# Performance work log

Hardware: AMD Instinct MI355X
Metric: run time of the kernel (lower is better)

The kernel has to match this reference:

```python
"""Hybrid decoder block with parallel head groups (Hymba-style integration).

One layer: x -> x + W_out[ SSD_group(n) || ShortConv_group(n) ],  n = RMSNorm(x)
           h -> h + SwiGLU(RMSNorm(h)); output = RMSNorm_final(h).
Both head groups read the same normalised input through ONE combined input
projection whose columns are partitioned among the groups; their outputs are
concatenated over head groups and mixed by ONE output projection.

Inputs:  x (BATCH, SEQ, D_MODEL) float32, plus per-layer weights stacked over DEPTH.
Output:  (BATCH, SEQ, D_MODEL).
"""
import jax, jax.numpy as jnp
from jax import lax
import numpy as np

D_MODEL = 2048
BATCH = 4
SEQ = 4096
DEPTH = 1

D_SSM = D_MODEL
SSM_HEADDIM = 64
SSM_HEADS = D_SSM // SSM_HEADDIM
SSM_GROUPS = 8
SSM_STATE = 128
SSM_CONV = 4
CHUNK = 128
DT_MIN = 1e-3
DT_MAX = 1e-1
D_CONV = D_MODEL
SHORT_CONV = 3
D_MIX = D_SSM + D_CONV
D_FF = -(-(8 * D_MODEL) // (3 * 256)) * 256
EPS = 1e-5

D_XBC = D_SSM + 2 * SSM_GROUPS * SSM_STATE
OFF_Z = 0
OFF_XBC = OFF_Z + D_SSM
OFF_DT = OFF_XBC + D_XBC
OFF_CB = OFF_DT + SSM_HEADS
OFF_CC = OFF_CB + D_CONV
OFF_CX = OFF_CC + D_CONV
D_IN = OFF_CX + D_CONV


def _rmsnorm(x, g):
    xf = x.astype(jnp.float32)
    y = xf * lax.rsqrt(jnp.mean(xf * xf, axis=-1, keepdims=True) + EPS)
    return (y * g.astype(jnp.float32)).astype(x.dtype)


def _causal_dwconv(u, w):
    """Depthwise causal conv over positions. u (B,S,C), w (K,C): y_t = sum_k w[k] u_{t-K+1+k}."""
    K = w.shape[0]
    S = u.shape[1]
    up = jnp.pad(u, ((0, 0), (K - 1, 0), (0, 0)))
    y = up[:, K - 1:K - 1 + S] * w[K - 1]
    for k in range(K - 1):
        y = y + up[:, k:k + S] * w[k]
    return y


def _ssd_chunked(xh, dt, A, Bm, Cm):
    """Mamba-2 SSD: h_t = exp(dt_t A) h_{t-1} + dt_t x_t B_t^T,  y_t = C_t h_t.
    xh (b,S,H,P), dt (b,S,H) f32, A (H,) f32, Bm/Cm (b,S,G,N). Returns (b,S,H,P) f32."""
    b, S, H, P = xh.shape
    G, N = Bm.shape[2], Bm.shape[3]
    R = H // G
    nc = S // CHUNK
    f32 = jnp.float32
    X = (xh.astype(f32) * dt[..., None]).reshape(b, nc, CHUNK, G, R, P)
    dA = jnp.moveaxis((dt * A).reshape(b, nc, CHUNK, G, R), 2, -1)
    Bc = Bm.astype(f32).reshape(b, nc, CHUNK, G, N)
    Cc = Cm.astype(f32).reshape(b, nc, CHUNK, G, N)
    dA_cs = jnp.cumsum(dA, axis=-1)
    causal = jnp.tril(jnp.ones((CHUNK, CHUNK), dtype=bool))
    seg = dA_cs[..., :, None] - dA_cs[..., None, :]
    L = jnp.exp(jnp.where(causal, seg, -jnp.inf))
    CB = jnp.einsum('bclgn,bcsgn->bcgls', Cc, Bc)
    M = CB[:, :, :, None] * L
    y_diag = jnp.einsum('bcgrls,bcsgrp->bclgrp', M, X)
    decay_states = jnp.exp(dA_cs[..., -1:] - dA_cs)
    states = jnp.einsum('bclgn,bcgrl,bclgrp->bcgrpn', Bc, decay_states, X)
    chunk_decay = jnp.exp(dA_cs[..., -1])

    def step(h, inp):
        dec, st = inp
        return h * dec[..., None, None] + st, h

    h0 = jnp.zeros((b, G, R, P, N), f32)
    _, prev = lax.scan(step, h0, (jnp.moveaxis(chunk_decay, 1, 0), jnp.moveaxis(states, 1, 0)))
    prev = jnp.moveaxis(prev, 0, 1)
    y_off = jnp.einsum('bclgn,bcgrpn,bcgrl->bclgrp', Cc, prev, jnp.exp(dA_cs))
    return (y_diag + y_off).reshape(b, S, H, P)


def _ssd_group(z, xbc, dt_raw, conv_w, conv_b, dt_bias, A_log, Dskip, norm_g):
    b, S, _ = z.shape
    xbc = jax.nn.silu(_causal_dwconv(xbc, conv_w) + conv_b)
    xs = xbc[..., :D_SSM].reshape(b, S, SSM_HEADS, SSM_HEADDIM)
    Bm = xbc[..., D_SSM:D_SSM + SSM_GROUPS * SSM_STATE].reshape(b, S, SSM_GROUPS, SSM_STATE)
    Cm = xbc[..., D_SSM + SSM_GROUPS * SSM_STATE:].reshape(b, S, SSM_GROUPS, SSM_STATE)
    dt = jax.nn.softplus(dt_raw.astype(jnp.float32) + dt_bias.astype(jnp.float32))
    A = -jnp.exp(A_log.astype(jnp.float32))
    y = _ssd_chunked(xs, dt, A, Bm, Cm)
    y = y + Dskip.astype(jnp.float32)[:, None] * xs.astype(jnp.float32)
    y = y.reshape(b, S, D_SSM).astype(z.dtype)
    return _rmsnorm(y * jax.nn.silu(z), norm_g)


def _shortconv_group(gb, gc, u, conv_w):
    return gb * _causal_dwconv(gc * u, conv_w)


def setup_inputs(seed: int = 0) -> dict:
    key = jax.random.key(seed)
    ks = jax.random.split(key, 16)
    f32 = jnp.float32
    nrm = lambda k, shape, s: jax.random.normal(k, shape, f32) * s
    x = jax.random.normal(ks[0], (BATCH, SEQ, D_MODEL), f32)
    norm_mix_g = 1.0 + nrm(ks[1], (DEPTH, D_MODEL), 0.02)
    w_in = nrm(ks[2], (DEPTH, D_MODEL, D_IN), D_MODEL ** -0.5)
    ssm_conv_w = nrm(ks[3], (DEPTH, SSM_CONV, D_XBC), SSM_CONV ** -0.5)
    ssm_conv_b = nrm(ks[4], (DEPTH, D_XBC), 0.02)
    dt0 = jnp.exp(jax.random.uniform(ks[5], (DEPTH, SSM_HEADS), f32)
                  * (np.log(DT_MAX) - np.log(DT_MIN)) + np.log(DT_MIN))
    ssm_dt_bias = dt0 + jnp.log(-jnp.expm1(-dt0))
    ssm_A_log = jnp.log(jax.random.uniform(ks[6], (DEPTH, SSM_HEADS), f32, 1.0, 16.0))
    ssm_D = 1.0 + nrm(ks[7], (DEPTH, SSM_HEADS), 0.1)
    ssm_norm_g = 1.0 + nrm(ks[8], (DEPTH, D_SSM), 0.02)
    sc_conv_w = nrm(ks[9], (DEPTH, SHORT_CONV, D_CONV), SHORT_CONV ** -0.5)
    w_out = nrm(ks[10], (DEPTH, D_MIX, D_MODEL), D_MIX ** -0.5)
    norm_ffn_g = 1.0 + nrm(ks[11], (DEPTH, D_MODEL), 0.02)
    w_gate = nrm(ks[12], (DEPTH, D_MODEL, D_FF), D_MODEL ** -0.5)
    w_up = nrm(ks[13], (DEPTH, D_MODEL, D_FF), D_MODEL ** -0.5)
    w_down = nrm(ks[14], (DEPTH, D_FF, D_MODEL), D_FF ** -0.5)
    norm_final_g = 1.0 + nrm(ks[15], (D_MODEL,), 0.02)
    return {"x": x, "norm_mix_g": norm_mix_g, "w_in": w_in, "ssm_conv_w": ssm_conv_w,
            "ssm_conv_b": ssm_conv_b, "ssm_dt_bias": ssm_dt_bias, "ssm_A_log": ssm_A_log,
            "ssm_D": ssm_D, "ssm_norm_g": ssm_norm_g, "sc_conv_w": sc_conv_w, "w_out": w_out,
            "norm_ffn_g": norm_ffn_g, "w_gate": w_gate, "w_up": w_up, "w_down": w_down,
            "norm_final_g": norm_final_g}


def reference(x, norm_mix_g, w_in, ssm_conv_w, ssm_conv_b, ssm_dt_bias, ssm_A_log, ssm_D,
              ssm_norm_g, sc_conv_w, w_out, norm_ffn_g, w_gate, w_up, w_down, norm_final_g):
    h = x
    for l in range(DEPTH):
        n = _rmsnorm(h, norm_mix_g[l])
        proj = jnp.einsum('bsd,de->bse', n, w_in[l])
        y_ssm = _ssd_group(proj[..., OFF_Z:OFF_XBC], proj[..., OFF_XBC:OFF_DT],
                           proj[..., OFF_DT:OFF_CB], ssm_conv_w[l], ssm_conv_b[l],
                           ssm_dt_bias[l], ssm_A_log[l], ssm_D[l], ssm_norm_g[l])
        y_sc = _shortconv_group(proj[..., OFF_CB:OFF_CC], proj[..., OFF_CC:OFF_CX],
                                proj[..., OFF_CX:D_IN], sc_conv_w[l])
        y_mix = jnp.concatenate([y_ssm, y_sc], axis=-1)
        h = h + jnp.einsum('bse,ed->bsd', y_mix, w_out[l])
        n2 = _rmsnorm(h, norm_ffn_g[l])
        g = jnp.einsum('bsd,df->bsf', n2, w_gate[l])
        u = jnp.einsum('bsd,df->bsf', n2, w_up[l])
        h = h + jnp.einsum('bsf,fd->bsd', jax.nn.silu(g) * u, w_down[l])
    return _rmsnorm(h, norm_final_g)
```

## Files before the change

### kernel.hip

```cpp
#include <hip/hip_runtime.h>
#include <hip/hip_cooperative_groups.h>
#include <cstdio>
namespace cg = cooperative_groups;

#define LAS __attribute__((address_space(3)))
typedef unsigned short bf16_t;
typedef short bf16x8 __attribute__((ext_vector_type(8)));
typedef float f32x4 __attribute__((ext_vector_type(4)));
typedef unsigned u32x4 __attribute__((ext_vector_type(4)));
typedef unsigned u32x2 __attribute__((ext_vector_type(2)));

constexpr int M_ = 16384, D_ = 2048, DIN = 12320, NPROJ = 12288, DFF = 5632, DMIX = 4096, NGU = 11264;
constexpr int SEQ = 4096;
constexpr float EPS = 1e-5f;
constexpr int LDS_BYTES = 159744;
constexpr int XCD_BAR_WORDS_C = 3456;
#ifndef PROBE_PHASE
#define PROBE_PHASE -1
#endif
#define NREP(k) ((PROBE_PHASE == (k)) ? 1 + (p.ph_hi < 100) : 1)
constexpr int TAB_OFF = 131072;

constexpr size_t WS_PROJ = 0;
constexpr size_t WS_R = (size_t)M_ * NPROJ * 2;
constexpr size_t WS_XN = WS_R;
constexpr size_t WS_BTIN = WS_R + (size_t)M_ * D_ * 2;
constexpr size_t WS_YMIX = WS_R;
constexpr size_t WS_H1F = 0;
constexpr size_t WS_H1B = (size_t)M_ * D_ * 4;
constexpr size_t WS_HFF = WS_H1B + (size_t)M_ * D_ * 2;
constexpr size_t WS_SSQ3 = WS_HFF + (size_t)M_ * DFF * 2;
constexpr size_t WS_NEED = WS_R + (size_t)M_ * DMIX * 2;
constexpr size_t DO_BTOUT = 0;
constexpr size_t DO_BTGU = (size_t)D_ * DMIX * 2;
constexpr size_t DO_BTDN = DO_BTGU + (size_t)NGU * D_ * 2;
constexpr size_t DO_DT = DO_BTDN + (size_t)D_ * DFF * 2;
constexpr size_t DO_SSQ1 = DO_DT + (size_t)M_ * 32 * 4;
constexpr size_t DO_SSQ2 = DO_SSQ1 + (size_t)M_ * 32 * 4;
constexpr size_t DO_XBAR = (size_t)M_ * D_ * 4 - 16384;
static_assert(DO_SSQ2 + (size_t)M_ * 32 * 4 <= DO_XBAR && XCD_BAR_WORDS_C * 4 <= 16384, "d_out scratch");

static_assert(WS_SSQ3 + (size_t)M_ * 32 * 4 <= WS_R, "ws overlay");

struct Params {
    const float* x; const float* norm_mix_g; const float* w_in; const float* ssm_conv_w; const float* ssm_conv_b;
    const float* ssm_dt_bias; const float* ssm_A_log; const float* ssm_D; const float* ssm_norm_g; const float* sc_conv_w;
    const float* w_out; const float* norm_ffn_g; const float* w_gate; const float* w_up; const float* w_down; const float* norm_final_g;
    float* out; unsigned char* ws; int ph_lo, ph_hi;
};

typedef float f32x2_t __attribute__((ext_vector_type(2)));
typedef __bf16 bf16x2_t __attribute__((ext_vector_type(2)));
__device__ __forceinline__ unsigned cvt_pk_bf16(float lo, float hi) { const f32x2_t v = {lo, hi}; return __builtin_bit_cast(unsigned, __builtin_convertvector(v, bf16x2_t)); }
__device__ __forceinline__ float bflo(unsigned u) { return __uint_as_float(u << 16); }
__device__ __forceinline__ float bfhi(unsigned u) { return __uint_as_float(u & 0xffff0000u); }
__device__ __forceinline__ int lane_id() { int l; asm volatile("v_mbcnt_lo_u32_b32 %0, -1, 0\n\tv_mbcnt_hi_u32_b32 %0, -1, %0" : "=v"(l)); return l; }
__device__ __forceinline__ float silu_f(float v) { return v * __builtin_amdgcn_rcpf(1.0f + __expf(-v)); }

__device__ __forceinline__ size_t ssq_idx(int row, int part) { return ((size_t)(row >> 5) * 32 + part) * 32 + (row & 31); }

namespace pg8 {
constexpr int BM = 256, BK = 64, HALF = 128, HTB = HALF * BK * 2, STAGE_BYTES = 8 * HTB, NXCD = 8, WGM = 8;
__device__ __forceinline__ int lds_byte(int r, int c) { const int st = (r >> 4) * 2 + (c >> 5), rr = r & 15, cc = c & 31, ob = rr * 64 + cc * 2; return st * 1024 + (ob ^ (((ob >> 9) & 1) << 5)); }
__device__ __forceinline__ void stage_rc(int b, int& R, int& C) { const int st = b / 1024, sb = b % 1024, swz = sb ^ (((sb >> 9) & 1) << 5); R = (st >> 1) * 16 + swz / 64; C = (st & 1) * 32 + (swz % 64) / 2; }
__device__ __forceinline__ int perm32(int rho) { const int n = rho >> 4, i = rho & 15; return 8 * (i >> 2) + 4 * n + (i & 3); }
struct Unit { int pm, pn; };
struct Gemm { const bf16_t* A; const bf16_t* Bt; int M, N, K; };
struct StaticOrder {
    int nM, nN, nwg, G, c;
    __device__ void init(int M, int N, int G_, int c_) { nM = M / BM; nN = N / BM; nwg = nM * nN; G = G_; c = c_; }
    __device__ bool next(int i, Unit& u) const {
        const long L = (long)i * G + c; if (L >= nwg) return false;
        int wgid = (int)L; { const int q = nwg / NXCD, r = nwg % NXCD, xcd = wgid % NXCD, off = wgid / NXCD; wgid = (xcd < r ? xcd * (q + 1) : r * (q + 1) + (xcd - r) * q) + off; }
        const int nig = WGM * nN, gid = wgid / nig, fm = gid * WGM, gsz = (nM - fm) < WGM ? (nM - fm) : WGM;
        u.pm = fm + ((wgid % nig) % gsz); u.pn = (wgid % nig) / gsz; return true;
    }
};
template <class Epi>
__device__ __forceinline__ void gemm_phase(LAS unsigned char* lds, const Gemm g, const StaticOrder& S, const Epi& E, int wv) {
    const int wid = wv, lane = lane_id(), tid = wid * 64 + lane, wr = wid >> 2, wc = wid & 3, fr = lane & 15, fq = lane >> 4;
    const int K = g.K, nt = K / BK;
    unsigned voffA[2], voffB[2];
#pragma unroll
    for (int i = 0; i < 2; ++i) { int R, C; stage_rc(tid * 16 + i * 8192, R, C); const int Rb = (R & ~31) + perm32(R & 31);
        voffA[i] = (unsigned)(R * K + C) * 2u; voffB[i] = (unsigned)(Rb * K + C) * 2u; }
    const size_t kstep = (size_t)(BK * 2);
    const size_t hstep = (size_t)HALF * K * 2;
    const size_t tstep = 2 * hstep;
    const unsigned ldsw = (unsigned)wid * 1024u;
    const int aoff = lds_byte(wr * 64 + fr, fq * 8), boff = lds_byte(wc * 32 + fr, fq * 8);
#define PG8_SA(b, h) (((b) * 2 + (h)) * HTB)
#define PG8_SB(b, h) ((4 + (b) * 2 + (h)) * HTB)
#define PG8_STAGE(bufoff, gbase, voff) do { _Pragma("unroll") for (int _i = 0; _i < 2; ++_i) \
        __builtin_amdgcn_global_load_lds((const unsigned*)((const char*)(gbase) + (voff)[_i]), (LAS unsigned*)(lds + (bufoff) + ldsw + _i * 8192), 16, 0, 0); } while (0)
#define PG8_LDA(dst, b, h) do { _Pragma("unroll") for (int m = 0; m < 4; ++m) _Pragma("unroll") for (int k = 0; k < 2; ++k) dst[m][k] = *(const LAS bf16x8*)(lds + PG8_SA(b, h) + aoff + m * 2048 + k * 1024); } while (0)
#define PG8_LDB(dst, b, h) do { _Pragma("unroll") for (int n = 0; n < 2; ++n) _Pragma("unroll") for (int k = 0; k < 2; ++k) dst[n][k] = *(const LAS bf16x8*)(lds + PG8_SB(b, h) + boff + n * 2048 + k * 1024); } while (0)
#define PG8_MMA(ai, bj, At, Bt) do { __builtin_amdgcn_s_setprio(1); _Pragma("unroll") for (int m = 0; m < 4; ++m) _Pragma("unroll") for (int n = 0; n < 2; ++n) _Pragma("unroll") for (int k = 0; k < 2; ++k) \
        acc[ai][bj][m][n] = __builtin_amdgcn_mfma_f32_16x16x32_bf16(Bt[n][k], At[m][k], acc[ai][bj][m][n], 0, 0, 0); __builtin_amdgcn_s_setprio(0); } while (0)
#define PG8_WAIT_V(n) asm volatile("s_waitcnt vmcnt(" #n ")" ::: "memory")
#define PG8_WAIT_L(n) asm volatile("s_waitcnt lgkmcnt(" #n ")" ::: "memory")
#define PG8_BAR __builtin_amdgcn_s_barrier()
#define PG8_SCHED __builtin_amdgcn_sched_barrier(0)
    Unit cur, nxt; int ui = 0;
    if (!S.next(0, cur)) return;
    f32x4 acc[2][2][4][2];
#pragma unroll
    for (int a = 0; a < 2; ++a)
#pragma unroll
        for (int b = 0; b < 2; ++b)
#pragma unroll
            for (int m = 0; m < 4; ++m)
#pragma unroll
                for (int n = 0; n < 2; ++n) acc[a][b][m][n] = (f32x4){0.f, 0.f, 0.f, 0.f};
    bf16x8 At[4][2], B0[2][2], B1[2][2];
    const char* cA = (const char*)g.A + (size_t)cur.pm * tstep; const char* cB = (const char*)g.Bt + (size_t)cur.pn * tstep;
    if constexpr (Epi::HAS_TAB) {
        Unit uu; for (int i = 0; i < 27 && S.next(i, uu); ++i) E.prep(uu, (LAS float*)(lds + TAB_OFF + i * 1024), tid);
    }
    PG8_STAGE(PG8_SB(0, 0), cB, voffB); PG8_STAGE(PG8_SB(0, 1), cB + hstep, voffB); PG8_STAGE(PG8_SA(0, 0), cA, voffA); PG8_STAGE(PG8_SA(0, 1), cA + hstep, voffA);
    if (wr == 1) PG8_BAR;
    PG8_WAIT_V(2); PG8_BAR;
    PG8_STAGE(PG8_SB(1, 0), cB + kstep, voffB); PG8_STAGE(PG8_SA(1, 0), cA + kstep, voffA); PG8_STAGE(PG8_SB(1, 1), cB + hstep + kstep, voffB);
    PG8_WAIT_V(6); PG8_BAR;
// ... 210 lines not shown
        if (more) { dn = tile_decode(p, un); tile_load(dn, tid, vn, scn); }
        tile_finish(t, d, tid, v, sc);
        if (!more) break;
        d = dn; u = un;
#pragma unroll
        for (int i = 0; i < 4; ++i) { v[i] = vn[i]; sc[i] = scn[i]; }
    }
}
__device__ void phase0(const Params& p, LAS unsigned char* lds, int wv) {
    const int lane = lane_id(), wave = wv, tid = wv * 64 + lane, G = gridDim.x;
    LAS float* t = (LAS float*)lds;
    bf16_t* bt_in = (bf16_t*)(p.ws + WS_BTIN);
    bf16_t* xn = (bf16_t*)(p.ws + WS_XN);
    for (int row = blockIdx.x * 8 + wave; row < M_; row += G * 8) {
        const f32x4* xr = (const f32x4*)(p.x + (size_t)row * D_);
        f32x4 v[8]; float ss = 0.f;
#pragma unroll
        for (int i = 0; i < 8; ++i) { v[i] = xr[lane + 64 * i]; ss += (v[i][0] * v[i][0] + v[i][1] * v[i][1]) + (v[i][2] * v[i][2] + v[i][3] * v[i][3]); }
#pragma unroll
        for (int o = 32; o >= 1; o >>= 1) ss += __shfl_xor(ss, o);
        const float rstd = rsqrtf(ss * (1.0f / 2048.0f) + EPS);
#pragma unroll
        for (int i = 0; i < 8; ++i) { const f32x4 g4 = ((const f32x4*)p.norm_mix_g)[lane + 64 * i];
            u32x2 w; w.x = cvt_pk_bf16(v[i][0] * rstd * g4[0], v[i][1] * rstd * g4[1]); w.y = cvt_pk_bf16(v[i][2] * rstd * g4[2], v[i][3] * rstd * g4[3]);
            *(u32x2*)(xn + (size_t)row * D_ + 4 * (lane + 64 * i)) = w; }
    }
    __syncthreads();
    conv_tiles(p, lds, 0, 16 * 193, blockIdx.x, G, tid);
}
__device__ void wconv_units(const Params& p, LAS unsigned char* lds, int first, int stride, int wv) {
    const int tid = wv * 64 + lane_id();
    __syncthreads();
    conv_tiles(p, lds, 16 * 193, 16 * 193 + 32 * 32 + 16 * 176 + 44 * 32, first, stride, tid);
}

__device__ void dt_units(const Params& p, LAS unsigned char* lds, int wv) {
    const int lane = lane_id(), w = wv, tid = wv * 64 + lane, fr = lane & 15, fq = lane >> 4;
    const bf16_t* xn = (const bf16_t*)(p.ws + WS_XN);
    const bf16_t* bt = (const bf16_t*)(p.ws + WS_BTIN) + (size_t)NPROJ * D_;
    float* dt = (float*)((unsigned char*)p.out + DO_DT);
    LAS float* red = (LAS float*)lds;
    for (int rb = blockIdx.x; rb < M_ / 64; rb += gridDim.x) {
        const int row0 = rb * 64;
        f32x4 acc[4][2];
#pragma unroll
        for (int m = 0; m < 4; ++m)
#pragma unroll
            for (int n = 0; n < 2; ++n) acc[m][n] = (f32x4){0.f, 0.f, 0.f, 0.f};
#pragma unroll 4
        for (int ks = 0; ks < 8; ++ks) {
            const int kb = w * 256 + ks * 32 + fq * 8;
            bf16x8 a[4], b[2];
#pragma unroll
            for (int m = 0; m < 4; ++m) a[m] = *(const bf16x8*)(xn + (size_t)(row0 + 16 * m + fr) * D_ + kb);
#pragma unroll
            for (int n = 0; n < 2; ++n) b[n] = *(const bf16x8*)(bt + (size_t)(16 * n + fr) * D_ + kb);
#pragma unroll
            for (int m = 0; m < 4; ++m)
#pragma unroll
                for (int n = 0; n < 2; ++n) acc[m][n] = __builtin_amdgcn_mfma_f32_16x16x32_bf16(a[m], b[n], acc[m][n], 0, 0, 0);
        }
#pragma unroll
        for (int m = 0; m < 4; ++m)
#pragma unroll
            for (int n = 0; n < 2; ++n)
#pragma unroll
                for (int j = 0; j < 4; ++j) red[w * 2048 + (16 * m + 4 * fq + j) * 32 + 16 * n + fr] = acc[m][n][j];
        __syncthreads();
        {
            const int idx = tid * 4, r = idx >> 5, c = idx & 31;
            f32x4 s = (f32x4){0.f, 0.f, 0.f, 0.f};
#pragma unroll
            for (int ww = 0; ww < 8; ++ww) s += *(LAS const f32x4*)(red + ww * 2048 + idx);
            const f32x4 bias = *(const f32x4*)(p.ssm_dt_bias + c);
            f32x4 o;
#pragma unroll
            for (int j = 0; j < 4; ++j) { const float v = s[j] + bias[j]; o[j] = v > 20.f ? v : log1pf(expf(v)); }
            *(f32x4*)(dt + (size_t)(row0 + r) * 32 + c) = o;
        }
        __syncthreads();
    }
}

__device__ void bc_conv_phase(const Params& p, LAS unsigned char* lds, int wv) {
    const int tid = wv * 64 + lane_id(), cv = tid & 7, run = tid >> 3;
    bf16_t* proj = (bf16_t*)(p.ws + WS_PROJ);
    LAS u32x4* stash = (LAS u32x4*)lds;
    for (int sq = blockIdx.x; sq < 4 * 32; sq += gridDim.x) {
        const int b = sq >> 5, slab = sq & 31;
        const int xcol = 2048 + slab * 64 + cv * 8;
        float wk[4][8], bs[8];
#pragma unroll
        for (int k = 0; k < 4; ++k) { const f32x4 a = *(const f32x4*)(p.ssm_conv_w + k * 4096 + xcol), c = *(const f32x4*)(p.ssm_conv_w + k * 4096 + xcol + 4);
#pragma unroll
            for (int j = 0; j < 4; ++j) { wk[k][j] = a[j]; wk[k][4 + j] = c[j]; } }
        { const f32x4 a = *(const f32x4*)(p.ssm_conv_b + xcol), c = *(const f32x4*)(p.ssm_conv_b + xcol + 4);
#pragma unroll
          for (int j = 0; j < 4; ++j) { bs[j] = a[j]; bs[4 + j] = c[j]; } }
        __syncthreads();
#pragma unroll 1
        for (int tile = 0; tile < 8; ++tile) {
            bf16_t* base = proj + (size_t)(b * SEQ + tile * 512 + run * 8) * NPROJ + 2048 + xcol;
            u32x4 raw[11];
#pragma unroll
            for (int r = 0; r < 11; ++r) {
                const int row = run * 8 + r - 3;
                if (row >= 0) raw[r] = *(const u32x4*)(base + (long)(r - 3) * NPROJ);
                else raw[r] = (tile == 0) ? (u32x4){0u, 0u, 0u, 0u} : stash[(row + 3) * 8 + cv];
            }
            u32x4 ov[8];
#pragma unroll
            for (int j = 0; j < 8; ++j) {
                float o[8];
#pragma unroll
                for (int q = 0; q < 4; ++q) {
                    const unsigned x0 = raw[j][q], x1 = raw[j + 1][q], x2 = raw[j + 2][q], x3 = raw[j + 3][q];
                    o[2 * q] = silu_f(bs[2 * q] + wk[0][2 * q] * bflo(x0) + wk[1][2 * q] * bflo(x1) + wk[2][2 * q] * bflo(x2) + wk[3][2 * q] * bflo(x3));
                    o[2 * q + 1] = silu_f(bs[2 * q + 1] + wk[0][2 * q + 1] * bfhi(x0) + wk[1][2 * q + 1] * bfhi(x1) + wk[2][2 * q + 1] * bfhi(x2) + wk[3][2 * q + 1] * bfhi(x3));
                }
                ov[j].x = cvt_pk_bf16(o[0], o[1]); ov[j].y = cvt_pk_bf16(o[2], o[3]); ov[j].z = cvt_pk_bf16(o[4], o[5]); ov[j].w = cvt_pk_bf16(o[6], o[7]);
            }
            asm volatile("s_waitcnt vmcnt(0) lgkmcnt(0)" ::: "memory");
            __syncthreads();
            if (run == 63) { stash[0 * 8 + cv] = raw[8]; stash[1 * 8 + cv] = raw[9]; stash[2 * 8 + cv] = raw[10]; }
#pragma unroll
            for (int j = 0; j < 8; ++j) *(u32x4*)(base + (long)j * NPROJ) = ov[j];
            __syncthreads();
        }
    }
}

constexpr int SROW = 272;
constexpr int L_CM = 0, L_BM = 34816, L_BDT = 69632, L_XT = 104448, L_HB = 121856  , L_CS = 156672, L_DT = 157184, L_CW = 157696  ;
__device__ __forceinline__ int swz_off(int row, int kblk) { return row * SROW + ((kblk ^ ((row >> 3) & 7)) << 4); }
__device__ __forceinline__ void ssd_load(u32x4 (&raw)[5], const bf16_t* base, bool first, int l0) {
#pragma unroll
    for (int r = 0; r < 5; ++r) raw[r] = (first && (l0 + r - 3) < 0) ? (u32x4){0u, 0u, 0u, 0u} : *(const u32x4*)(base + (long)(r - 3) * NPROJ);
}
template <int GI>
__device__ __forceinline__ void ssd_conv(LAS unsigned char* lds, const u32x4 (&raw)[5], int cv, int l0, float sa, float sb) {
    LAS const f32x4* cw = (LAS const f32x4*)(lds + L_CW) + cv * 10;
    float o0[8], o1[8];
#pragma unroll
    for (int hq = 0; hq < 2; ++hq) {
        const f32x4 w0 = cw[0 + hq], w1 = cw[2 + hq], w2 = cw[4 + hq], w3 = cw[6 + hq], bs = cw[8 + hq];
#pragma unroll
        for (int e2 = 0; e2 < 2; ++e2) {
            const int q = hq * 2 + e2;
            const unsigned x0 = raw[0][q], x1 = raw[1][q], x2 = raw[2][q], x3 = raw[3][q], x4 = raw[4][q];
            const int ea = e2 * 2, eb = e2 * 2 + 1;
            const float va = bs[ea] + w0[ea] * bflo(x0) + w1[ea] * bflo(x1) + w2[ea] * bflo(x2) + w3[ea] * bflo(x3);
            const float vb = bs[eb] + w0[eb] * bfhi(x0) + w1[eb] * bfhi(x1) + w2[eb] * bfhi(x2) + w3[eb] * bfhi(x3);
            const float ua = bs[ea] + w0[ea] * bflo(x1) + w1[ea] * bflo(x2) + w2[ea] * bflo(x3) + w3[ea] * bflo(x4);
            const float ub = bs[eb] + w0[eb] * bfhi(x1) + w1[eb] * bfhi(x2) + w2[eb] * bfhi(x3) + w3[eb] * bfhi(x4);
            o0[2 * q] = silu_f(va); o0[2 * q + 1] = silu_f(vb); o1[2 * q] = silu_f(ua); o1[2 * q + 1] = silu_f(ub);
        }
    }
    if (GI == 0) {
#pragma unroll
        for (int e = 0; e < 8; ++e) { const int prow = cv * 8 + e;
            *(LAS unsigned*)(lds + L_XT + swz_off(prow, l0 >> 3) + (l0 & 7) * 2) = cvt_pk_bf16(o0[e] * sa, o1[e] * sb); }
    } else {
        u32x4 w0; w0.x = cvt_pk_bf16(o0[0], o0[1]); w0.y = cvt_pk_bf16(o0[2], o0[3]); w0.z = cvt_pk_bf16(o0[4], o0[5]); w0.w = cvt_pk_bf16(o0[6], o0[7]);
        u32x4 w1; w1.x = cvt_pk_bf16(o1[0], o1[1]); w1.y = cvt_pk_bf16(o1[2], o1[3]); w1.z = cvt_pk_bf16(o1[4], o1[5]); w1.w = cvt_pk_bf16(o1[6], o1[7]);
        const int nb = ((GI - 1) & 1) * 64 + cv * 8;
        if (GI < 3) {
            *(LAS u32x4*)(lds + L_BM + l0 * SROW + nb * 2) = w0; *(LAS u32x4*)(lds + L_BM + (l0 + 1) * SROW + nb * 2) = w1;
#pragma unroll
            for (int e = 0; e < 8; ++e) { const int nrow = nb + e;
                *(LAS unsigned*)(lds + L_BDT + swz_off(nrow, l0 >> 3) + (l0 & 7) * 2) = cvt_pk_bf16(o0[e] * sa, o1[e] * sb); }
        } else {
            *(LAS u32x4*)(lds + L_CM + l0 * SROW + nb * 2) = w0; *(LAS u32x4*)(lds + L_CM + (l0 + 1) * SROW + nb * 2) = w1;
        }
    }
}
template <int GI>
__device__ __forceinline__ void ssd_put(LAS unsigned char* lds, const u32x4 (&rw)[2], int cv, int l0, float sa, float sb) {
    const int nb = ((GI - 1) & 1) * 64 + cv * 8;
    if (GI < 3) {
        *(LAS u32x4*)(lds + L_BM + l0 * SROW + nb * 2) = rw[0]; *(LAS u32x4*)(lds + L_BM + (l0 + 1) * SROW + nb * 2) = rw[1];
#pragma unroll
        for (int q = 0; q < 4; ++q) {
            *(LAS unsigned*)(lds + L_BDT + swz_off(nb + 2 * q, l0 >> 3) + (l0 & 7) * 2) = cvt_pk_bf16(bflo(rw[0][q]) * sa, bflo(rw[1][q]) * sb);
            *(LAS unsigned*)(lds + L_BDT + swz_off(nb + 2 * q + 1, l0 >> 3) + (l0 & 7) * 2) = cvt_pk_bf16(bfhi(rw[0][q]) * sa, bfhi(rw[1][q]) * sb);
        }
    } else {
        *(LAS u32x4*)(lds + L_CM + l0 * SROW + nb * 2) = rw[0]; *(LAS u32x4*)(lds + L_CM + (l0 + 1) * SROW + nb * 2) = rw[1];
    }
}
__device__ void ssd_unit(const Params& p, LAS unsigned char* lds, int b, int h, int wv) {
    const int lane = lane_id(), w = wv, tid = wv * 64 + lane, fr = lane & 15, fq = lane >> 4;
    const int g = h >> 2;
    const bf16_t* proj = (const bf16_t*)(p.ws + WS_PROJ);
    const float* dtg = (const float*)((const unsigned char*)p.out + DO_DT);
    bf16_t* ymix = (bf16_t*)(p.ws + WS_YMIX);
    float* ssq1 = (float*)((unsigned char*)p.out + DO_SSQ1);
    LAS float* CSv = (LAS float*)(lds + L_CS);
    LAS float* DTv = (LAS float*)(lds + L_DT);
    LAS float* CW = (LAS float*)(lds + L_CW);
    const float Aneg = -__expf(p.ssm_A_log[h]);
    const float Dh = p.ssm_D[h];
    for (int idx = tid; idx < 320; idx += 512) {
        const int e = idx & 7, k = (idx >> 3) % 5, cvi = idx / 40;
        const int xcol = h * 64 + cvi * 8 + e;
        CW[idx] = (k < 4) ? p.ssm_conv_w[k * 4096 + xcol] : p.ssm_conv_b[xcol];
    }
    for (int idx = tid; idx < 64 * 17; idx += 512) *(LAS u32x4*)(lds + L_HB + idx * 16) = (u32x4){0u, 0u, 0u, 0u};
    f32x4 Hacc[4];
#pragma unroll
    for (int pt = 0; pt < 4; ++pt) Hacc[pt] = (f32x4){0.f, 0.f, 0.f, 0.f};
    __syncthreads();
    const int cv = lane & 7;
    const int l0 = 16 * w + 2 * (lane >> 3);
    const int srcl = (w & 3) * 16 + 2 * (lane >> 3);
    u32x4 r0[5], r1[2], r2[2], r3[2], r4[2];
    const bf16_t* pbase = proj + (size_t)(b * SEQ + l0) * NPROJ + 2048 + cv * 8;
    const int xc0 = h * 64, xc1 = 2048 + g * 128, xc2 = xc1 + 64, xc3 = 3072 + g * 128, xc4 = xc3 + 64;
    ssd_load(r0, pbase + xc0, true, l0);
    r1[0] = *(const u32x4*)(pbase + xc1); r1[1] = *(const u32x4*)(pbase + xc1 + NPROJ); r2[0] = *(const u32x4*)(pbase + xc2); r2[1] = *(const u32x4*)(pbase + xc2 + NPROJ);
    r3[0] = *(const u32x4*)(pbase + xc3); r3[1] = *(const u32x4*)(pbase + xc3 + NPROJ); r4[0] = *(const u32x4*)(pbase + xc4); r4[1] = *(const u32x4*)(pbase + xc4 + NPROJ);
    float dt0n = dtg[(size_t)(b * SEQ + lane) * 32 + h], dt1n = dtg[(size_t)(b * SEQ + 64 + lane) * 32 + h];
    for (int c = 0; c < 32; ++c) {
        const int row0 = b * SEQ + c * 128;
        const float dt0 = dt0n, dt1 = dt1n;
        float a0 = dt0 * Aneg, a1 = dt1 * Aneg;
#pragma unroll
        for (int o = 1; o < 64; o <<= 1) { const float t0 = __shfl_up(a0, o), t1 = __shfl_up(a1, o); if (lane >= o) { a0 += t0; a1 += t1; } }
        a1 += __shfl(a0, 63);
        const float cs_end = __shfl(a1, 63);
        if (w == 0) { CSv[lane] = a0; CSv[64 + lane] = a1; DTv[lane] = dt0; DTv[64 + lane] = dt1; }
        const float csv = (w >= 4) ? a1 : a0, dtv = (w >= 4) ? dt1 : dt0;
        const float cs_l0 = __shfl(csv, srcl), cs_l1 = __shfl(csv, srcl + 1), dt_l0 = __shfl(dtv, srcl), dt_l1 = __shfl(dtv, srcl + 1);
        const float dec0 = __expf(cs_end - cs_l0), dec1 = __expf(cs_end - cs_l1);
        ssd_conv<0>(lds, r0, cv, l0, dt_l0, dt_l1);
        ssd_put<1>(lds, r1, cv, l0, dec0, dec1); ssd_put<2>(lds, r2, cv, l0, dec0, dec1);
        ssd_put<3>(lds, r3, cv, l0, 0.f, 0.f);   ssd_put<4>(lds, r4, cv, l0, 0.f, 0.f);
        __builtin_amdgcn_sched_barrier(0);
        if (c + 1 < 32) {
            const bf16_t* cb = pbase + (size_t)(c + 1) * 128 * NPROJ;
            ssd_load(r0, cb + xc0, false, l0);
            r1[0] = *(const u32x4*)(cb + xc1); r1[1] = *(const u32x4*)(cb + xc1 + NPROJ); r2[0] = *(const u32x4*)(cb + xc2); r2[1] = *(const u32x4*)(cb + xc2 + NPROJ);
            r3[0] = *(const u32x4*)(cb + xc3); r3[1] = *(const u32x4*)(cb + xc3 + NPROJ); r4[0] = *(const u32x4*)(cb + xc4); r4[1] = *(const u32x4*)(cb + xc4 + NPROJ);
            dt0n = dtg[(size_t)(row0 + 128 + lane) * 32 + h]; dt1n = dtg[(size_t)(row0 + 192 + lane) * 32 + h];
        }
        __builtin_amdgcn_sched_barrier(0);
        u32x2 zr[4];
#pragma unroll
        for (int pt = 0; pt < 4; ++pt) zr[pt] = *(const u32x2*)(proj + (size_t)(row0 + 16 * w + fr) * NPROJ + h * 64 + 16 * pt + 4 * fq);
        asm volatile("s_waitcnt lgkmcnt(0)" ::: "memory"); __builtin_amdgcn_s_barrier(); asm volatile("" ::: "memory");
        const int lrow = 16 * w + fr;
        const int hb_cur = L_HB + (c & 1) * 17408, hb_nxt = L_HB + ((c + 1) & 1) * 17408;
        bf16x8 cf[4];
#pragma unroll
        for (int ks = 0; ks < 4; ++ks) cf[ks] = *(LAS const bf16x8*)(lds + L_CM + lrow * SROW + (32 * ks + 8 * fq) * 2);
        const float cs_l = CSv[lrow], dt_l = DTv[lrow];
        asm volatile("" ::: "memory");
        const int dd = fr - 4 * fq; const float ddiag = Dh / dt_l;
        f32x4 y[4];
        { const float el = __expf(cs_l);
#pragma unroll
          for (int pt = 0; pt < 4; ++pt) { f32x4 a = (f32x4){0.f, 0.f, 0.f, 0.f};
#pragma unroll
            for (int ks = 0; ks < 4; ++ks) { const bf16x8 hf = *(LAS const bf16x8*)(lds + hb_cur + (16 * pt + fr) * SROW + (32 * ks + 8 * fq) * 2);
                a = __builtin_amdgcn_mfma_f32_16x16x32_bf16(hf, cf[ks], a, 0, 0, 0); }
            y[pt] = a * el; } }
#pragma unroll
        for (int j = 0; j < 8; ++j) {
            if (j <= w) {
                f32x4 gacc = (f32x4){0.f, 0.f, 0.f, 0.f};
#pragma unroll
                for (int ks = 0; ks < 4; ++ks) { const bf16x8 bf = *(LAS const bf16x8*)(lds + L_BM + (16 * j + fr) * SROW + (32 * ks + 8 * fq) * 2);
                    gacc = __builtin_amdgcn_mfma_f32_16x16x32_bf16(bf, cf[ks], gacc, 0, 0, 0); }
                const f32x4 css = *(LAS const f32x4*)(CSv + 16 * j + 4 * fq);
                float mv[4];
#pragma unroll
                for (int i = 0; i < 4; ++i) { float v = gacc[i] * __expf(cs_l - css[i]);
                    if (j == w) { v = (i <= dd) ? v : 0.f; if (i == dd) v += ddiag; }
                    mv[i] = v; }
                u32x2 wv2; wv2.x = cvt_pk_bf16(mv[0], mv[1]); wv2.y = cvt_pk_bf16(mv[2], mv[3]);
                *(LAS u32x2*)(lds + L_CM + lrow * SROW + (16 * j + 4 * fq) * 2) = wv2;
            } else if (j == w + 1 && (w & 1) == 0) {
                *(LAS u32x2*)(lds + L_CM + lrow * SROW + (16 * j + 4 * fq) * 2) = (u32x2){0u, 0u};
            }
        }
        asm volatile("" ::: "memory");
        { const float de = __expf(cs_end);
#pragma unroll
          for (int pt = 0; pt < 4; ++pt) Hacc[pt] *= de; }
        const int nks2 = (w >> 1) + 1;
#pragma unroll
        for (int ks = 0; ks < 4; ++ks) {
            bf16x8 xf[4];
#pragma unroll
            for (int pt = 0; pt < 4; ++pt) xf[pt] = *(LAS const bf16x8*)(lds + L_XT + swz_off(16 * pt + fr, 4 * ks + fq));
            if (ks < nks2) { const bf16x8 mf = *(LAS const bf16x8*)(lds + L_CM + lrow * SROW + (32 * ks + 8 * fq) * 2);
#pragma unroll
                for (int pt = 0; pt < 4; ++pt) y[pt] = __builtin_amdgcn_mfma_f32_16x16x32_bf16(xf[pt], mf, y[pt], 0, 0, 0); }
            const bf16x8 bdf = *(LAS const bf16x8*)(lds + L_BDT + swz_off(16 * w + fr, 4 * ks + fq));
#pragma unroll
            for (int pt = 0; pt < 4; ++pt) Hacc[pt] = __builtin_amdgcn_mfma_f32_16x16x32_bf16(bdf, xf[pt], Hacc[pt], 0, 0, 0);
        }
#pragma unroll
        for (int pt = 0; pt < 4; ++pt) { u32x2 wv2; wv2.x = cvt_pk_bf16(Hacc[pt][0], Hacc[pt][1]); wv2.y = cvt_pk_bf16(Hacc[pt][2], Hacc[pt][3]);
            *(LAS u32x2*)(lds + hb_nxt + (16 * pt + fr) * SROW + (16 * w + 4 * fq) * 2) = wv2; }
        { float ss = 0.f; const size_t orow = (size_t)(row0 + lrow);
#pragma unroll
          for (int pt = 0; pt < 4; ++pt) {
            const float z0 = bflo(zr[pt].x), z1 = bfhi(zr[pt].x), z2 = bflo(zr[pt].y), z3 = bfhi(zr[pt].y);
            const float v0 = y[pt][0] * silu_f(z0), v1 = y[pt][1] * silu_f(z1), v2 = y[pt][2] * silu_f(z2), v3 = y[pt][3] * silu_f(z3);
            ss += (v0 * v0 + v1 * v1) + (v2 * v2 + v3 * v3);
            u32x2 wv; wv.x = cvt_pk_bf16(v0, v1); wv.y = cvt_pk_bf16(v2, v3);
            *(u32x2*)(ymix + orow * DMIX + h * 64 + 16 * pt + 4 * fq) = wv; }
          ss += __shfl_xor(ss, 16); ss += __shfl_xor(ss, 32);
          if (fq == 0) ssq1[ssq_idx((int)orow, h)] = ss; }
        asm volatile("s_waitcnt lgkmcnt(0)" ::: "memory"); __builtin_amdgcn_s_barrier(); asm volatile("" ::: "memory");
    }
}
__device__ void sc_unit(const Params& p, int unit, int wv) {
    const int tid = wv * 64 + lane_id(), cvx = tid & 255, th = tid >> 8;
    const bf16_t* proj = (const bf16_t*)(p.ws + WS_PROJ);
    bf16_t* ymix = (bf16_t*)(p.ws + WS_YMIX);
    const int t0 = unit * 64 + th * 32, c0 = cvx * 8;
    float w0[8], w1[8], w2[8];
    { const f32x4* a = (const f32x4*)(p.sc_conv_w + c0); const f32x4* bq = (const f32x4*)(p.sc_conv_w + 2048 + c0); const f32x4* cq = (const f32x4*)(p.sc_conv_w + 4096 + c0);
#pragma unroll
      for (int q = 0; q < 2; ++q) { const f32x4 x0 = a[q], x1 = bq[q], x2 = cq[q];
#pragma unroll
        for (int j = 0; j < 4; ++j) { w0[q * 4 + j] = x0[j]; w1[q * 4 + j] = x1[j]; w2[q * 4 + j] = x2[j]; } } }
    float pm1[8], pm2[8];
#pragma unroll
    for (int e = 0; e < 8; ++e) { pm1[e] = 0.f; pm2[e] = 0.f; }
    if ((t0 & (SEQ - 1)) != 0) {
        const bf16_t* r2 = proj + (size_t)(t0 - 2) * NPROJ, * r1 = proj + (size_t)(t0 - 1) * NPROJ;
        const u32x4 c2 = *(const u32x4*)(r2 + 8192 + c0), x2 = *(const u32x4*)(r2 + 10240 + c0), c1 = *(const u32x4*)(r1 + 8192 + c0), x1 = *(const u32x4*)(r1 + 10240 + c0);
#pragma unroll
        for (int q = 0; q < 4; ++q) { pm2[2 * q] = bflo(c2[q]) * bflo(x2[q]); pm2[2 * q + 1] = bfhi(c2[q]) * bfhi(x2[q]); pm1[2 * q] = bflo(c1[q]) * bflo(x1[q]); pm1[2 * q + 1] = bfhi(c1[q]) * bfhi(x1[q]); }
    }
#pragma unroll 4
    for (int i = 0; i < 32; ++i) {
        const bf16_t* r = proj + (size_t)(t0 + i) * NPROJ;
        const u32x4 gb = *(const u32x4*)(r + 6144 + c0), gc = *(const u32x4*)(r + 8192 + c0), gx = *(const u32x4*)(r + 10240 + c0);
        float o[8];
#pragma unroll
        for (int q = 0; q < 4; ++q) {
            const float pa = bflo(gc[q]) * bflo(gx[q]), pb = bfhi(gc[q]) * bfhi(gx[q]);
            o[2 * q] = bflo(gb[q]) * (w0[2 * q] * pm2[2 * q] + w1[2 * q] * pm1[2 * q] + w2[2 * q] * pa);
            o[2 * q + 1] = bfhi(gb[q]) * (w0[2 * q + 1] * pm2[2 * q + 1] + w1[2 * q + 1] * pm1[2 * q + 1] + w2[2 * q + 1] * pb);
            pm2[2 * q] = pm1[2 * q]; pm2[2 * q + 1] = pm1[2 * q + 1]; pm1[2 * q] = pa; pm1[2 * q + 1] = pb;
        }
        u32x4 wv; wv.x = cvt_pk_bf16(o[0], o[1]); wv.y = cvt_pk_bf16(o[2], o[3]); wv.z = cvt_pk_bf16(o[4], o[5]); wv.w = cvt_pk_bf16(o[6], o[7]);
        *(u32x4*)(ymix + (size_t)(t0 + i) * DMIX + 2048 + c0) = wv;
    }
}
__device__ void phase2(const Params& p, LAS unsigned char* lds, int wv) {
    const int G = gridDim.x, bid = blockIdx.x;
    const bool split = G >= 256;
    if (!split || bid < 128) { for (int u = bid; u < 128; u += (split ? 128 : G)) ssd_unit(p, lds, u >> 5, u & 31, wv); }
    if (!split || bid >= 128) { for (int u = (split ? bid - 128 : bid); u < M_ / 64; u += (split ? G - 128 : G)) sc_unit(p, u, wv); }
    if (!split || bid >= 128) wconv_units(p, lds, split ? bid - 128 : bid, split ? G - 128 : G, wv);
}

__device__ void phase6(const Params& p, int wv) {
    const int lane = lane_id(), wave = wv;
    const float* h2 = (const float*)(p.ws + WS_H1F);
    const float* ssq3 = (const float*)(p.ws + WS_SSQ3);
    for (int row = blockIdx.x * 8 + wave; row < M_; row += gridDim.x * 8) {
        float s = (lane < 32) ? ssq3[ssq_idx(row, lane)] : 0.f;
#pragma unroll
        for (int o = 32; o >= 1; o >>= 1) s += __shfl_xor(s, o);
        const float rstd = rsqrtf(s * (1.0f / 2048.0f) + EPS);
        const f32x4* hr = (const f32x4*)(h2 + (size_t)row * D_);
        f32x4* orow = (f32x4*)(p.out + (size_t)row * D_);
#pragma unroll
        for (int i = 0; i < 8; ++i) { const f32x4 v = hr[lane + 64 * i], g4 = ((const f32x4*)p.norm_final_g)[lane + 64 * i]; orow[lane + 64 * i] = v * rstd * g4; }
    }
}


#define XB_TMO      128
#define XB_XCNT(j)  (256  + 64 * (j))
#define XB_XSUB(j)  (1280 + 64 * (j))
#define XB_XGEN(j)  (2304 + 64 * (j))
#define XB_TOP      3328
#define XB_TOPGEN   3392
#define XCD_BAR_WORDS 3456
#define XB_SPIN_CAP (1u << 18)
__device__ __forceinline__ unsigned xb_ld(unsigned* p)              { return __hip_atomic_load(p, __ATOMIC_RELAXED, __HIP_MEMORY_SCOPE_AGENT); }
__device__ __forceinline__ unsigned xb_add(unsigned* p, unsigned v) { return __hip_atomic_fetch_add(p, v, __ATOMIC_RELAXED, __HIP_MEMORY_SCOPE_AGENT); }
__device__ __forceinline__ unsigned xb_xcc_id() { return (unsigned)__builtin_amdgcn_s_getreg((3 << 11) | 20) & 0xFu; }
#define XB_SPIN(cond, bar) do { unsigned _sp = 0; while (cond) { __builtin_amdgcn_s_sleep(1); \
    if ((++_sp & 255u) == 0u) { if (xb_ld(&(bar)[XB_TMO])) break; if (_sp > XB_SPIN_CAP) { atomicAdd(&(bar)[XB_TMO], 1u); break; } } } } while (0)
struct XcdBarrier { unsigned* bar; unsigned x; volatile LAS unsigned* st; };
__device__ __forceinline__ void xcd_barrier_complete(unsigned* bar, unsigned x, unsigned& nloc, unsigned& nx) {
    const unsigned G = gridDim.x * gridDim.y * gridDim.z;
    unsigned sum, cnt, mine, sp = 0u;
    for (;;) {
        sum = 0u; cnt = 0u; mine = 0u;
#pragma unroll
        for (unsigned j = 0; j < 16; ++j) { const unsigned c = xb_ld(&bar[XB_XCNT(j)]); sum += c; cnt += (c > 0u) ? 1u : 0u; mine = (j == x) ? c : mine; }
        if (sum == G) break;
        __builtin_amdgcn_s_sleep(1);
        if ((++sp & 255u) == 0u) { if (xb_ld(&bar[XB_TMO])) break; if (sp > XB_SPIN_CAP) { atomicAdd(&bar[XB_TMO], 1u); break; } }
    }
    nloc = mine > 0u ? mine : 1u; nx = cnt > 0u ? cnt : 1u;
}
__device__ __forceinline__ void xcd_barrier(const XcdBarrier& b, bool leader) {
    asm volatile("s_waitcnt vmcnt(0)" ::: "memory");
    __syncthreads();
    if (leader) {
        unsigned* bar = b.bar;
        __builtin_amdgcn_s_waitcnt(0);
        unsigned nloc = b.st[0], nx = b.st[1];
        if (nloc == 0u) { xcd_barrier_complete(bar, b.x, nloc, nx); b.st[0] = nloc; b.st[1] = nx; }
        const unsigned old = xb_add(&bar[XB_XSUB(b.x)], 1u);
        const unsigned gen = old / nloc;
        if (old + 1u == (gen + 1u) * nloc) {
            __builtin_amdgcn_fence(__ATOMIC_RELEASE, "agent");
            asm volatile("s_waitcnt vmcnt(0)" ::: "memory");
            const unsigned og = xb_add(&bar[XB_TOP], 1u);
            const unsigned tg = og / nx;
            if (og + 1u == (tg + 1u) * nx) xb_add(&bar[XB_TOPGEN], 1u);
            else XB_SPIN(xb_ld(&bar[XB_TOPGEN]) == tg, bar);
            __builtin_amdgcn_fence(__ATOMIC_ACQUIRE, "agent");
            xb_add(&bar[XB_XGEN(b.x)], 1u);
            asm volatile("s_waitcnt vmcnt(0)" ::: "memory");
        } else {
            XB_SPIN(xb_ld(&bar[XB_XGEN(b.x)]) == gen, bar);
            __builtin_amdgcn_fence(__ATOMIC_ACQUIRE, "agent");
            asm volatile("s_waitcnt vmcnt(0)" ::: "memory");
        }
    }
    __syncthreads();
}

__global__ void __launch_bounds__(512) hymba_fwd(Params p) {
    extern __shared__ __attribute__((aligned(16))) unsigned char shm[];
    LAS unsigned char* lds = (LAS unsigned char*)shm;
    cg::grid_group grid = cg::this_grid();
    const int lo = p.ph_lo, hi = p.ph_hi;
    const int wv = __builtin_amdgcn_readfirstlane(threadIdx.x >> 6);
#ifdef DBG_CLEAR
    for (int i = threadIdx.x; i < LDS_BYTES / 16; i += 512) *(LAS u32x4*)(lds + i * 16) = (u32x4){0u, 0u, 0u, 0u};
    __syncthreads();
#endif
#define IN(k) (lo <= (k) && (k) < hi)
#define SEAM(k) do { if (IN(k) && IN((k) + 1)) { \
        asm volatile("s_waitcnt vmcnt(0) lgkmcnt(0)" ::: "memory"); __syncthreads();                 \
        if (wv == 0) { __builtin_amdgcn_fence(__ATOMIC_RELEASE, "agent"); asm volatile("s_waitcnt vmcnt(0)" ::: "memory"); }     \
        grid.sync(); \
        if (wv == 0) { __builtin_amdgcn_fence(__ATOMIC_ACQUIRE, "agent"); asm volatile("s_waitcnt vmcnt(0)" ::: "memory"); }     \
        __syncthreads(); } } while (0)
    volatile LAS unsigned* xst = (volatile LAS unsigned*)(lds + LDS_BYTES - 16);
    const bool xlead = (wv == 0) && (lane_id() == 0);
    if (xlead) { xst[0] = 0u; xst[1] = 0u; }
    __syncthreads();
    XcdBarrier xb; xb.bar = (unsigned*)((unsigned char*)p.out + DO_XBAR); xb.x = xb_xcc_id(); xb.st = xst;
    if (xlead) (void)xb_add(&xb.bar[XB_XCNT(xb.x)], 1u);
#define XSEAM(k) do { if (IN(k) && IN((k) + 1)) xcd_barrier(xb, (wv == 0) && (lane_id() == 0)); } while (0)
    if (IN(0)) for (int rep = 0; rep < NREP(0); ++rep) phase0(p, lds, wv);
    XSEAM(0);
    if (IN(1)) for (int rep = 0; rep < NREP(1); ++rep) {
        pg8::Gemm g{(const bf16_t*)(p.ws + WS_XN), (const bf16_t*)(p.ws + WS_BTIN), M_, NPROJ, D_}; pg8::StaticOrder S; S.init(M_, NPROJ, gridDim.x, blockIdx.x);
        EpiProj E{(bf16_t*)(p.ws + WS_PROJ)};
        pg8::gemm_phase<EpiProj>(lds, g, S, E, wv);
        dt_units(p, lds, wv);
    }
    XSEAM(1);
    if (IN(2)) bc_conv_phase(p, lds, wv);
    XSEAM(2);
    if (IN(3)) for (int rep = 0; rep < NREP(3); ++rep) phase2(p, lds, wv);
    XSEAM(3);
    if (IN(4)) for (int rep = 0; rep < NREP(4); ++rep) {
        pg8::Gemm g{(const bf16_t*)(p.ws + WS_YMIX), (const bf16_t*)((unsigned char*)p.out + DO_BTOUT), M_, D_, DMIX}; pg8::StaticOrder S; S.init(M_, D_, gridDim.x, blockIdx.x);
        EpiOut E{p.x, (float*)(p.ws + WS_H1F), (bf16_t*)(p.ws + WS_H1B), (const float*)((unsigned char*)p.out + DO_SSQ1), (float*)((unsigned char*)p.out + DO_SSQ2)};
        pg8::gemm_phase<EpiOut>(lds, g, S, E, wv);
    }
    XSEAM(4);
    if (IN(5)) for (int rep = 0; rep < NREP(5); ++rep) {
        pg8::Gemm g{(const bf16_t*)(p.ws + WS_H1B), (const bf16_t*)((unsigned char*)p.out + DO_BTGU), M_, NGU, D_}; pg8::StaticOrder S; S.init(M_, NGU, gridDim.x, blockIdx.x);
        EpiGU E{(const float*)((unsigned char*)p.out + DO_SSQ2), (bf16_t*)(p.ws + WS_HFF)};
        pg8::gemm_phase<EpiGU>(lds, g, S, E, wv);
    }
    XSEAM(5);
    if (IN(6)) {
        pg8::Gemm g{(const bf16_t*)(p.ws + WS_HFF), (const bf16_t*)((unsigned char*)p.out + DO_BTDN), M_, D_, DFF}; pg8::StaticOrder S; S.init(M_, D_, gridDim.x, blockIdx.x);
        EpiDown E{(float*)(p.ws + WS_H1F), (float*)(p.ws + WS_SSQ3)};
        pg8::gemm_phase<EpiDown>(lds, g, S, E, wv);
    }
    XSEAM(6);
    if (p.ph_hi > 1000) grid.sync();
    if (IN(7)) for (int rep = 0; rep < NREP(7); ++rep) phase6(p, wv);
#undef IN
#undef SEAM
}

extern "C" void kernel_launch(void* const* d_in, const int* in_sizes, int n_in, void* d_out, int out_size, void* d_ws, size_t ws_size, hipStream_t stream) {
    static int grid = 0;
    if (grid == 0) {
        if (n_in != 16 || out_size != M_ * D_ || ws_size < WS_NEED) { fprintf(stderr, "kernel_launch: unexpected shapes (n_in %d out %d ws %zu, need %zu)\n", n_in, out_size, ws_size, (size_t)WS_NEED); grid = -1; return; }
        int dev = 0, cus = 0, per_cu = 0;
        (void)hipGetDevice(&dev);
        (void)hipDeviceGetAttribute(&cus, hipDeviceAttributeMultiprocessorCount, dev);
        if (hipFuncSetAttribute((const void*)hymba_fwd, hipFuncAttributeMaxDynamicSharedMemorySize, LDS_BYTES) != hipSuccess) { fprintf(stderr, "kernel_launch: hipFuncSetAttribute failed\n"); grid = -1; return; }
        if (hipOccupancyMaxActiveBlocksPerMultiprocessor(&per_cu, (const void*)hymba_fwd, 512, LDS_BYTES) != hipSuccess || per_cu < 1) { fprintf(stderr, "kernel_launch: occupancy query failed (%d)\n", per_cu); (void)hipGetLastError(); per_cu = 1; }
        grid = cus * per_cu;
    }
    if (grid < 0) return;
    Params p{};
    p.x = (const float*)d_in[0]; p.norm_mix_g = (const float*)d_in[1]; p.w_in = (const float*)d_in[2]; p.ssm_conv_w = (const float*)d_in[3]; p.ssm_conv_b = (const float*)d_in[4];
    p.ssm_dt_bias = (const float*)d_in[5]; p.ssm_A_log = (const float*)d_in[6]; p.ssm_D = (const float*)d_in[7]; p.ssm_norm_g = (const float*)d_in[8]; p.sc_conv_w = (const float*)d_in[9];
    p.w_out = (const float*)d_in[10]; p.norm_ffn_g = (const float*)d_in[11]; p.w_gate = (const float*)d_in[12]; p.w_up = (const float*)d_in[13]; p.w_down = (const float*)d_in[14]; p.norm_final_g = (const float*)d_in[15];
    p.out = (float*)d_out; p.ws = (unsigned char*)d_ws;
#ifdef DBG_MEMSET
    (void)hipMemsetAsync(d_ws, 0, WS_NEED, stream); (void)hipMemsetAsync(d_out, 0, (size_t)out_size * 4, stream);
#endif
#ifndef N_CUTS
#define N_CUTS 1
#endif
    for (int li = 0; li < N_CUTS; ++li) {
        p.ph_lo = (N_CUTS == 8) ? li : 0; p.ph_hi = (N_CUTS == 8) ? li + 1 : 8;
        (void)hipMemsetAsync((unsigned char*)d_out + DO_XBAR, 0, XCD_BAR_WORDS * sizeof(unsigned), stream);
    void* args[] = {&p};
        hipError_t e = hipLaunchCooperativeKernel((const void*)hymba_fwd, dim3(grid), dim3(512), args, LDS_BYTES, stream);
        if (e != hipSuccess) fprintf(stderr, "kernel_launch: cooperative launch failed: %s (grid %d)\n", hipGetErrorString(e), grid);
    }
}
```

Measured before the change: 2.267 ms.

## Overlap B/C conv with SSD units via per-tile flags instead of grid barrier

Removes the separate B/C depthwise-conv phase and its grid-wide barrier. The conv sequences now run inside phase2 on the blocks that otherwise do the short-conv work (or on all blocks when the grid is small). Conv blocks publish per-sequence tile progress flags in d_out scratch. SSD units spin-wait on these flags before loading each group of four chunks. This lets the SSD scan start while the conv is still producing B/C, at the cost of spin-waits, extra flag memsets, and a risk of stalls or timeouts if scheduling order is unlucky.

```diff
diff --git a/kernel.hip b/kernel.hip
--- a/kernel.hip
+++ b/kernel.hip
@@ -38,7 +38,8 @@
 constexpr size_t DO_SSQ1 = DO_DT + (size_t)M_ * 32 * 4;
 constexpr size_t DO_SSQ2 = DO_SSQ1 + (size_t)M_ * 32 * 4;
 constexpr size_t DO_XBAR = (size_t)M_ * D_ * 4 - 16384;
-static_assert(DO_SSQ2 + (size_t)M_ * 32 * 4 <= DO_XBAR && XCD_BAR_WORDS_C * 4 <= 16384, "d_out scratch");
+constexpr size_t DO_BCFLAG = DO_XBAR - 4096;
+static_assert(DO_SSQ2 + (size_t)M_ * 32 * 4 <= DO_BCFLAG && XCD_BAR_WORDS_C * 4 <= 16384, "d_out scratch");
 
 static_assert(WS_SSQ3 + (size_t)M_ * 32 * 4 <= WS_R, "ws overlay");
 
@@ -415,11 +416,12 @@
     }
 }
 
-__device__ void bc_conv_phase(const Params& p, LAS unsigned char* lds, int wv) {
+__device__ void bc_sequences(const Params& p, LAS unsigned char* lds, int first, int stride, int wv) {
     const int tid = wv * 64 + lane_id(), cv = tid & 7, run = tid >> 3;
     bf16_t* proj = (bf16_t*)(p.ws + WS_PROJ);
     LAS u32x4* stash = (LAS u32x4*)lds;
-    for (int sq = blockIdx.x; sq < 4 * 32; sq += gridDim.x) {
+    unsigned* bcflag = (unsigned*)((unsigned char*)p.out + DO_BCFLAG);
+    for (int sq = first; sq < 4 * 32; sq += stride) {
         const int b = sq >> 5, slab = sq & 31;
         const int xcol = 2048 + slab * 64 + cv * 8;
         float wk[4][8], bs[8];
@@ -457,8 +459,13 @@
             __syncthreads();
             if (run == 63) { stash[0 * 8 + cv] = raw[8]; stash[1 * 8 + cv] = raw[9]; stash[2 * 8 + cv] = raw[10]; }
 #pragma unroll
-            for (int j = 0; j < 8; ++j) *(u32x4*)(base + (long)j * NPROJ) = ov[j];
+            for (int j = 0; j < 8; ++j) { const bf16_t* q = base + (long)j * NPROJ;
+                asm volatile("global_store_dwordx4 %0, %1, off sc1" :: "v"(q), "v"(ov[j]) : "memory"); }
+            asm volatile("s_waitcnt vmcnt(0) lgkmcnt(0)" ::: "memory");
             __syncthreads();
+            if (wv == 0) {
+                if (lane_id() == 0) __hip_atomic_store(bcflag + sq, (unsigned)(tile + 1), __ATOMIC_RELAXED, __HIP_MEMORY_SCOPE_AGENT);
+            }
         }
     }
 }
@@ -520,6 +527,21 @@
     } else {
         *(LAS u32x4*)(lds + L_CM + l0 * SROW + nb * 2) = rw[0]; *(LAS u32x4*)(lds + L_CM + (l0 + 1) * SROW + nb * 2) = rw[1];
     }
+}
+__device__ __forceinline__ void bc_wait(unsigned* f, unsigned need, int wv) {
+    if (wv == 0) {
+    unsigned sp = 0;
+    for (;;) {
+        const unsigned a = __hip_atomic_load(f, __ATOMIC_RELAXED, __HIP_MEMORY_SCOPE_AGENT), b2 = __hip_atomic_load(f + 1, __ATOMIC_RELAXED, __HIP_MEMORY_SCOPE_AGENT);
+        const unsigned c = __hip_atomic_load(f + 16, __ATOMIC_RELAXED, __HIP_MEMORY_SCOPE_AGENT), d = __hip_atomic_load(f + 17, __ATOMIC_RELAXED, __HIP_MEMORY_SCOPE_AGENT);
+        const unsigned m = min(min(a, b2), min(c, d));
+        if (__builtin_amdgcn_readfirstlane(m) >= need) break;
+        __builtin_amdgcn_s_sleep(4);
+        if (++sp > (1u << 19)) break;
+    }
+    __builtin_amdgcn_fence(__ATOMIC_ACQUIRE, "agent"); asm volatile("s_waitcnt vmcnt(0)" ::: "memory");
+    }
+    asm volatile("s_waitcnt lgkmcnt(0)" ::: "memory"); __builtin_amdgcn_s_barrier(); asm volatile("" ::: "memory");
 }
 __device__ void ssd_unit(const Params& p, LAS unsigned char* lds, int b, int h, int wv) {
     const int lane = lane_id(), w = wv, tid = wv * 64 + lane, fr = lane & 15, fq = lane >> 4;
@@ -549,6 +571,8 @@
     u32x4 r0[5], r1[2], r2[2], r3[2], r4[2];
     const bf16_t* pbase = proj + (size_t)(b * SEQ + l0) * NPROJ + 2048 + cv * 8;
     const int xc0 = h * 64, xc1 = 2048 + g * 128, xc2 = xc1 + 64, xc3 = 3072 + g * 128, xc4 = xc3 + 64;
+    unsigned* bcf = (unsigned*)((unsigned char*)p.out + DO_BCFLAG) + b * 32 + 2 * g;
+    bc_wait(bcf, 1u, wv);
     ssd_load(r0, pbase + xc0, true, l0);
     r1[0] = *(const u32x4*)(pbase + xc1); r1[1] = *(const u32x4*)(pbase + xc1 + NPROJ); r2[0] = *(const u32x4*)(pbase + xc2); r2[1] = *(const u32x4*)(pbase + xc2 + NPROJ);
     r3[0] = *(const u32x4*)(pbase + xc3); r3[1] = *(const u32x4*)(pbase + xc3 + NPROJ); r4[0] = *(const u32x4*)(pbase + xc4); r4[1] = *(const u32x4*)(pbase + xc4 + NPROJ);
@@ -570,6 +594,7 @@
         ssd_put<3>(lds, r3, cv, l0, 0.f, 0.f);   ssd_put<4>(lds, r4, cv, l0, 0.f, 0.f);
         __builtin_amdgcn_sched_barrier(0);
         if (c + 1 < 32) {
+            if (((c + 1) & 3) == 0) bc_wait(bcf, (unsigned)(((c + 1) >> 2) + 1), wv);
             const bf16_t* cb = pbase + (size_t)(c + 1) * 128 * NPROJ;
             ssd_load(r0, cb + xc0, false, l0);
             r1[0] = *(const u32x4*)(cb + xc1); r1[1] = *(const u32x4*)(cb + xc1 + NPROJ); r2[0] = *(const u32x4*)(cb + xc2); r2[1] = *(const u32x4*)(cb + xc2 + NPROJ);
@@ -688,7 +713,9 @@
 __device__ void phase2(const Params& p, LAS unsigned char* lds, int wv) {
     const int G = gridDim.x, bid = blockIdx.x;
     const bool split = G >= 256;
+    if (!split) bc_sequences(p, lds, bid, G, wv);
     if (!split || bid < 128) { for (int u = bid; u < 128; u += (split ? 128 : G)) ssd_unit(p, lds, u >> 5, u & 31, wv); }
+    if (split && bid >= 128) bc_sequences(p, lds, bid - 128, G - 128, wv);
     if (!split || bid >= 128) { for (int u = (split ? bid - 128 : bid); u < M_ / 64; u += (split ? G - 128 : G)) sc_unit(p, u, wv); }
     if (!split || bid >= 128) wconv_units(p, lds, split ? bid - 128 : bid, split ? G - 128 : G, wv);
 }
@@ -799,8 +826,6 @@
         dt_units(p, lds, wv);
     }
     XSEAM(1);
-    if (IN(2)) bc_conv_phase(p, lds, wv);
-    XSEAM(2);
     if (IN(3)) for (int rep = 0; rep < NREP(3); ++rep) phase2(p, lds, wv);
     XSEAM(3);
     if (IN(4)) for (int rep = 0; rep < NREP(4); ++rep) {
@@ -852,7 +877,7 @@
 #endif
     for (int li = 0; li < N_CUTS; ++li) {
         p.ph_lo = (N_CUTS == 8) ? li : 0; p.ph_hi = (N_CUTS == 8) ? li + 1 : 8;
-        (void)hipMemsetAsync((unsigned char*)d_out + DO_XBAR, 0, XCD_BAR_WORDS * sizeof(unsigned), stream);
+        (void)hipMemsetAsync((unsigned char*)d_out + DO_BCFLAG, 0, 4096 + XCD_BAR_WORDS * sizeof(unsigned), stream);
     void* args[] = {&p};
         hipError_t e = hipLaunchCooperativeKernel((const void*)hymba_fwd, dim3(grid), dim3(512), args, LDS_BYTES, stream);
         if (e != hipSuccess) fprintf(stderr, "kernel_launch: cooperative launch failed: %s (grid %d)\n", hipGetErrorString(e), grid);
```

Measured after the change: 2.221 ms. -2.0%, faster.
